# Kernel tuning notes

Measured on AMD Instinct MI355X. Metric: run time of the kernel, lower is better.

The kernel has to match this reference:

```python
"""Hybrid bidirectional encoder layer (Griffin-style parallel gated branches).

Inputs:
  x   (BATCH, SEQ, D_MODEL) float32 residual stream
  mem (BATCH, N_MEM, D_MODEL) float32 fixed memory tokens
  per-layer parameters stacked over a leading DEPTH axis, plus final norm gain.
Output:
  (BATCH, SEQ, D_MODEL) float32

Per layer:
  h += W_out( sig(g_a) * Up_a(GQA(qk-rmsnorm, 2-D axial rotary)) + sig(g_p) * Up_p(MultiScalePool) )
  h += CrossAttn(rmsnorm(h), rmsnorm(mem))
  h += W2 relu(W1 rmsnorm(h))^2
then a final RMSNorm.
"""
import jax, jax.numpy as jnp
from jax import lax
import numpy as np

D_MODEL = 1024
BATCH = 16
SEQ = 2048
DEPTH = 1

N_MEM = 256
GRID_W = 64
HEAD_DIM = 64
N_Q_HEADS = D_MODEL // 128
N_KV_HEADS = N_Q_HEADS // 4
Q_PER_KV = N_Q_HEADS // N_KV_HEADS
ATTN_WIDTH = N_Q_HEADS * HEAD_DIM
KV_WIDTH = N_KV_HEADS * HEAD_DIM
POOL_WINDOWS = (2, 4, 8, 16)
N_POOL_GROUPS = len(POOL_WINDOWS)
POOL_WIDTH = D_MODEL // 2
POOL_GROUP = POOL_WIDTH // N_POOL_GROUPS
N_BRANCHES = 2
IN_WIDTH = ATTN_WIDTH + 2 * KV_WIDTH + POOL_WIDTH + N_BRANCHES * D_MODEL
Q_BLOCK = 128
ROPE_THETA = 10000.0
ROPE_AXIS_DIM = HEAD_DIM // 2
ROPE_FREQS = ROPE_AXIS_DIM // 2
N_X_HEADS = 4
X_HEAD_DIM = D_MODEL // N_X_HEADS
D_FF = 4 * D_MODEL
EPS = 1e-6


def rmsnorm(x, g):
    xf = x.astype(jnp.float32)
    y = xf * lax.rsqrt(jnp.mean(xf * xf, axis=-1, keepdims=True) + EPS)
    return (y * g.astype(jnp.float32)).astype(x.dtype)


def axial_rope_tables(seq_len):
    rows = seq_len // GRID_W
    row = jnp.repeat(jnp.arange(rows), GRID_W)
    col = jnp.tile(jnp.arange(GRID_W), rows)
    inv = ROPE_THETA ** (-jnp.arange(0, ROPE_AXIS_DIM, 2, dtype=jnp.float32) / ROPE_AXIS_DIM)
    ang = jnp.stack([row, col], axis=1).astype(jnp.float32)[:, :, None] * inv
    return jnp.cos(ang)[:, None, :, None, :], jnp.sin(ang)[:, None, :, None, :]


def apply_rope(x, cos, sin):
    b, s, h, _ = x.shape
    xr = x.reshape(b, s, h, 2, 2, ROPE_FREQS).astype(jnp.float32)
    rot = jnp.stack([-xr[..., 1, :], xr[..., 0, :]], axis=-2)
    return (xr * cos + rot * sin).reshape(x.shape).astype(x.dtype)


def gqa_block_attention(q, k, v):
    b, s, kvh, g, hd = q.shape
    nb = s // Q_BLOCK
    qb = q.reshape(b, nb, Q_BLOCK, kvh, g, hd).transpose(1, 0, 2, 3, 4, 5)
    scale = HEAD_DIM ** -0.5

    def one_block(q_blk):
        sc = jnp.einsum('bqkgd,bskd->bkgqs', q_blk, k).astype(jnp.float32) * scale
        p = jax.nn.softmax(sc, axis=-1).astype(v.dtype)
        return jnp.einsum('bkgqs,bskd->bqkgd', p, v)

    o = lax.map(one_block, qb)
    return o.transpose(1, 0, 2, 3, 4, 5).reshape(b, s, kvh * g * hd)


def multiscale_pool(u):
    b, s, ng, c = u.shape
    uf = u.astype(jnp.float32)
    csum = jnp.concatenate([jnp.zeros((b, 1, ng, c), jnp.float32), jnp.cumsum(uf, axis=1)], axis=1)
    t = jnp.arange(s)
    outs = []
    for gi, w in enumerate(POOL_WINDOWS):
        lo = jnp.clip(t - w // 2, 0, s)
        hi = jnp.clip(t + (w - w // 2), 0, s)
        win_sum = csum[:, hi, gi] - csum[:, lo, gi]
        cnt = (hi - lo).astype(jnp.float32)[None, :, None]
        outs.append(win_sum / cnt - uf[:, :, gi])
    return jnp.stack(outs, axis=2).astype(u.dtype)


def setup_inputs(seed: int = 0) -> dict:
    key = jax.random.key(seed)
    ks = jax.random.split(key, 24)
    f32 = jnp.float32

    def w(k, shape, fan_in):
        return jax.random.normal(k, shape, f32) * (fan_in ** -0.5)

    def gain(k, shape):
        return 1.0 + 0.02 * jax.random.normal(k, shape, f32)

    L = DEPTH
    return {
        "x": jax.random.normal(ks[0], (BATCH, SEQ, D_MODEL), f32),
        "mem": jax.random.normal(ks[1], (BATCH, N_MEM, D_MODEL), f32),
        "g_mix": gain(ks[2], (L, D_MODEL)),
        "w_in": w(ks[3], (L, D_MODEL, IN_WIDTH), D_MODEL),
        "b_gate": 0.01 * jax.random.normal(ks[4], (L, N_BRANCHES * D_MODEL), f32),
        "g_q": gain(ks[5], (L, HEAD_DIM)),
        "g_k": gain(ks[6], (L, HEAD_DIM)),
        "w_attn_up": w(ks[7], (L, ATTN_WIDTH, D_MODEL), ATTN_WIDTH),
        "pool_w": w(ks[8], (L, N_POOL_GROUPS, POOL_GROUP, POOL_GROUP), POOL_GROUP),
        "pool_scale": gain(ks[9], (L, POOL_WIDTH)),
        "w_pool_up": w(ks[10], (L, POOL_WIDTH, D_MODEL), POOL_WIDTH),
        "w_out": w(ks[11], (L, D_MODEL, D_MODEL), D_MODEL),
        "g_cross": gain(ks[12], (L, D_MODEL)),
        "g_mem": gain(ks[13], (L, D_MODEL)),
        "w_xq": w(ks[14], (L, D_MODEL, D_MODEL), D_MODEL),
        "w_xkv": w(ks[15], (L, D_MODEL, 2 * D_MODEL), D_MODEL),
        "w_xo": w(ks[16], (L, D_MODEL, D_MODEL), D_MODEL),
        "g_ffn": gain(ks[17], (L, D_MODEL)),
        "w_ff1": w(ks[18], (L, D_MODEL, D_FF), D_MODEL),
        "w_ff2": w(ks[19], (L, D_FF, D_MODEL), D_FF),
        "g_final": gain(ks[20], (D_MODEL,)),
    }


def reference(x, mem, g_mix, w_in, b_gate, g_q, g_k, w_attn_up, pool_w, pool_scale, w_pool_up,
              w_out, g_cross, g_mem, w_xq, w_xkv, w_xo, g_ffn, w_ff1, w_ff2, g_final):
    b, s, d = x.shape
    m_len = mem.shape[1]
    cos, sin = axial_rope_tables(s)
    h = x
    for l in range(DEPTH):
        n1 = rmsnorm(h, g_mix[l])
        proj = n1 @ w_in[l]
        q, k, v, u, gates = jnp.split(
            proj,
            np.cumsum([ATTN_WIDTH, KV_WIDTH, KV_WIDTH, POOL_WIDTH]).tolist(),
            axis=-1)
        q = rmsnorm(q.reshape(b, s, N_Q_HEADS, HEAD_DIM), g_q[l])
        k = rmsnorm(k.reshape(b, s, N_KV_HEADS, HEAD_DIM), g_k[l])
        q = apply_rope(q, cos, sin).reshape(b, s, N_KV_HEADS, Q_PER_KV, HEAD_DIM)
        k = apply_rope(k, cos, sin)
        v = v.reshape(b, s, N_KV_HEADS, HEAD_DIM)
        a = gqa_block_attention(q, k, v) @ w_attn_up[l]
        pooled = multiscale_pool(u.reshape(b, s, N_POOL_GROUPS, POOL_GROUP))
        pm = jnp.einsum('bsgc,gcd->bsgd', pooled, pool_w[l]).reshape(b, s, POOL_WIDTH)
        p = (pm * pool_scale[l]) @ w_pool_up[l]
        gt = jax.nn.sigmoid(gates + b_gate[l])
        g_a, g_p = jnp.split(gt, 2, axis=-1)
        h = h + (g_a * a + g_p * p) @ w_out[l]

        n2 = rmsnorm(h, g_cross[l])
        mn = rmsnorm(mem, g_mem[l])
        xq = (n2 @ w_xq[l]).reshape(b, s, N_X_HEADS, X_HEAD_DIM)
        xk, xv = jnp.split((mn @ w_xkv[l]).reshape(b, m_len, 2, N_X_HEADS, X_HEAD_DIM), 2, axis=2)
        xk, xv = xk[:, :, 0], xv[:, :, 0]
        sc = jnp.einsum('bshd,bmhd->bhsm', xq, xk).astype(jnp.float32) * (X_HEAD_DIM ** -0.5)
        pr = jax.nn.softmax(sc, axis=-1).astype(xv.dtype)
        xo = jnp.einsum('bhsm,bmhd->bshd', pr, xv).reshape(b, s, d)
        h = h + xo @ w_xo[l]

        n3 = rmsnorm(h, g_ffn[l])
        h = h + jnp.square(jax.nn.relu(n3 @ w_ff1[l])) @ w_ff2[l]
    return rmsnorm(h, g_final)
```

## Files before the change

### kernel.hip

```cpp
#include <hip/hip_runtime.h>
#include <hip/hip_cooperative_groups.h>
#include <hip/hip_bf16.h>
#include <cstdio>
#include <cstdint>
#include <cmath>
namespace cg = cooperative_groups;

#ifndef MK_PER_PHASE
#define MK_PER_PHASE 0
#endif

constexpr int DM = 1024, NB = 16, SEQ = 2048, TOK = NB * SEQ, NMEM = 256, MTOK = NB * NMEM;
constexpr int INW = 3328, DFF = 4096;
constexpr float EPS = 1e-6f;
constexpr float LOG2E = 1.4426950408889634f;
constexpr float QSCALE = 0.125f * LOG2E;
constexpr float XSCALE = 0.0625f * LOG2E;

namespace pg8 {
#define PG8_LAS __attribute__((address_space(3)))
typedef unsigned short bf16_t;
typedef short bf16x8 __attribute__((ext_vector_type(8)));
typedef float f32x4 __attribute__((ext_vector_type(4)));
typedef float f32x2 __attribute__((ext_vector_type(2)));
// ... 64 lines not shown
struct EpiP1 {
    static constexpr bool PERM = false, AFTER_DRAIN = false, HAS_MID = false;
    bf16_t *Q, *Kb, *Vb, *U, *Gt, *XK, *XVT; const float *bgate, *gq, *gk, *rope;
    __device__ __forceinline__ void mid(Acc&, const Unit&, int, int, int, int) const {}
    __device__ __forceinline__ void qk_rope(Acc& acc, const Unit& u, int wr, int wc, int fr, int fq, PG8_LAS float* xch, int wid, int bj, const float* gain, float oscale, bf16_t* out, int ldo, int ocol0) const {
#pragma unroll
        for (int ai = 0; ai < 2; ++ai)
#pragma unroll
            for (int m = 0; m < 4; ++m) {
                const f32x4 a = acc[ai][bj][m][0], b = acc[ai][bj][m][1];
                float s = (a[0] * a[0] + a[1] * a[1]) + (a[2] * a[2] + a[3] * a[3]) + (b[0] * b[0] + b[1] * b[1]) + (b[2] * b[2] + b[3] * b[3]);
                s += __shfl_xor(s, 16); s += __shfl_xor(s, 32);
                if (fq == 0) xch[wid * 128 + (ai * 4 + m) * 16 + fr] = s;
            }
        asm volatile("s_waitcnt lgkmcnt(0)" ::: "memory"); __builtin_amdgcn_s_barrier(); PG8_FENCE();
        const int axis = wc & 1;
        const int d0 = axis * 32 + 4 * fq;
        const f32x4 g0 = *(const f32x4*)(gain + d0), g1 = *(const f32x4*)(gain + d0 + 16);
        const int gridrow0 = (u.pm & 7) * 4 + wr;
#pragma unroll
        for (int ai = 0; ai < 2; ++ai)
#pragma unroll
            for (int m = 0; m < 4; ++m) {
                const int xi = (ai * 4 + m) * 16 + fr;
                const float tot = xch[wid * 128 + xi] + xch[(wid ^ 1) * 128 + xi];
                const float rs = __builtin_amdgcn_rsqf(tot * (1.0f / 64.0f) + EPS) ;
                const int pos = axis ? (m * 16 + fr) : (gridrow0 + 2 * ai);
                const f32x4 cs = *(const f32x4*)(rope + pos * 16 + 4 * fq), sn = *(const f32x4*)(rope + 1024 + pos * 16 + 4 * fq);
                const f32x4 x0 = acc[ai][bj][m][0] * rs * g0, x1 = acc[ai][bj][m][1] * rs * g1;
                const f32x4 y0 = (x0 * cs - x1 * sn) * oscale, y1 = (x1 * cs + x0 * sn) * oscale;
                bf16_t* rowp = out + (size_t)(u.pm * BM + ai * HALF + wr * 64 + m * 16 + fr) * ldo + ocol0 + wc * 32 + 4 * fq;
                u32x2 w0, w1; w0.x = pk_bf16(y0[0], y0[1]); w0.y = pk_bf16(y0[2], y0[3]); w1.x = pk_bf16(y1[0], y1[1]); w1.y = pk_bf16(y1[2], y1[3]);
                *(u32x2*)(rowp) = w0; *(u32x2*)(rowp + 16) = w1;
                PG8_FENCE();
            }
        asm volatile("s_waitcnt lgkmcnt(0)" ::: "memory"); __builtin_amdgcn_s_barrier(); PG8_FENCE();
    }
    __device__ __forceinline__ void operator()(Acc& acc, const Unit& u, int wr, int wc, int fr, int fq, PG8_LAS float* xch, int wid) const { PG8_OPAQUE(fr);
        if (u.id == 0) {
            if (u.pn < 2) {
                qk_rope(acc, u, wr, wc, fr, fq, xch, wid, 0, gq, QSCALE, Q, 512, u.pn * 256);
                qk_rope(acc, u, wr, wc, fr, fq, xch, wid, 1, gq, QSCALE, Q, 512, u.pn * 256 + 128);
            } else if (u.pn == 2) {
                qk_rope(acc, u, wr, wc, fr, fq, xch, wid, 0, gk, 1.0f, Kb, 128, 0);
#pragma unroll
                for (int ai = 0; ai < 2; ++ai)
#pragma unroll
                    for (int m = 0; m < 4; ++m) { bf16_t* rowp = Vb + (size_t)(u.pm * BM + ai * HALF + wr * 64 + m * 16 + fr) * 128 + wc * 32 + 4 * fq;
#pragma unroll
                        for (int n = 0; n < 2; ++n) { const f32x4 v = acc[ai][1][m][n]; u32x2 w; w.x = pk_bf16(v[0], v[1]); w.y = pk_bf16(v[2], v[3]); *(u32x2*)(rowp + n * 16) = w; } }
            } else if (u.pn < 5) {
                store_tile_bf16_np(acc, U + (size_t)u.pm * BM * 512 + (u.pn - 3) * 256, 512, wr, wc, fr, fq);
            } else {
                const int gc0 = (u.pn - 5) * 256 + wc * 32 + 4 * fq;
                f32x4 bv[2][2];
#pragma unroll
                for (int bj = 0; bj < 2; ++bj)
#pragma unroll
                    for (int n = 0; n < 2; ++n) bv[bj][n] = *(const f32x4*)(bgate + gc0 + bj * HALF + n * 16);
#pragma unroll
                for (int ai = 0; ai < 2; ++ai)
#pragma unroll
                    for (int m = 0; m < 4; ++m) { bf16_t* rowp = Gt + (size_t)(u.pm * BM + ai * HALF + wr * 64 + m * 16 + fr) * 2048 + gc0;
#pragma unroll
                        for (int bj = 0; bj < 2; ++bj)
#pragma unroll
                            for (int n = 0; n < 2; ++n) { f32x4 z = acc[ai][bj][m][n] + bv[bj][n]; f32x4 s;
#pragma unroll
                                for (int j = 0; j < 4; ++j) { const float zz = fminf(fmaxf(z[j], -30.f), 30.f); s[j] = __builtin_amdgcn_rcpf(1.0f + __builtin_amdgcn_exp2f(-zz * LOG2E)); }
                                u32x2 w; w.x = pk_bf16(s[0], s[1]); w.y = pk_bf16(s[2], s[3]); *(u32x2*)(rowp + bj * HALF + n * 16) = w; }
                        PG8_FENCE(); }
            }
        } else if (u.id == 1) {
            store_tile_bf16_np(acc, XK + (size_t)u.pm * BM * 1024 + u.pn * 256, 1024, wr, wc, fr, fq);
        } else {
            store_tile_bf16_np(acc, XVT + (size_t)u.pm * BM * 4096 + u.pn * 256, 4096, wr, wc, fr, fq);
        }
    }
};

struct EpiMix {
    static constexpr bool PERM = true, AFTER_DRAIN = false, HAS_MID = true;
    const bf16_t* Gt; bf16_t* MIX;
    __device__ __forceinline__ void mid(Acc& acc, const Unit& u, int wr, int wc, int fr, int fq) const { PG8_OPAQUE(fr);
#pragma unroll
        for (int ai = 0; ai < 2; ++ai)
#pragma unroll
            for (int m = 0; m < 4; ++m) { const bf16_t* grow = Gt + (size_t)(u.pm * BM + ai * HALF + wr * 64 + m * 16 + fr) * 2048 + u.pn * 256 + wc * 32 + 8 * fq;
#pragma unroll
                for (int bj = 0; bj < 2; ++bj) { const u32x4 ga = *(const u32x4*)(grow + bj * HALF), gp = *(const u32x4*)(grow + 1024 + bj * HALF);
                    f32x4 r0, r1;
                    r0[0] = bf_lo(ga.x) * __builtin_amdgcn_rcpf(bf_lo(gp.x)); r0[1] = bf_hi(ga.x) * __builtin_amdgcn_rcpf(bf_hi(gp.x));
                    r0[2] = bf_lo(ga.y) * __builtin_amdgcn_rcpf(bf_lo(gp.y)); r0[3] = bf_hi(ga.y) * __builtin_amdgcn_rcpf(bf_hi(gp.y));
                    r1[0] = bf_lo(ga.z) * __builtin_amdgcn_rcpf(bf_lo(gp.z)); r1[1] = bf_hi(ga.z) * __builtin_amdgcn_rcpf(bf_hi(gp.z));
                    r1[2] = bf_lo(ga.w) * __builtin_amdgcn_rcpf(bf_lo(gp.w)); r1[3] = bf_hi(ga.w) * __builtin_amdgcn_rcpf(bf_hi(gp.w));
                    acc[ai][bj][m][0] *= r0; acc[ai][bj][m][1] *= r1; }
                PG8_FENCE(); }
    }
    __device__ __forceinline__ void operator()(Acc& acc, const Unit& u, int wr, int wc, int fr, int fq, PG8_LAS float*, int) const { PG8_OPAQUE(fr);
#pragma unroll
        for (int ai = 0; ai < 2; ++ai)
#pragma unroll
            for (int m = 0; m < 4; ++m) { const size_t ro = (size_t)(u.pm * BM + ai * HALF + wr * 64 + m * 16 + fr); const int co = u.pn * 256 + wc * 32 + 8 * fq;
#pragma unroll
                for (int bj = 0; bj < 2; ++bj) { const u32x4 gp = *(const u32x4*)(Gt + ro * 2048 + 1024 + co + bj * HALF);
                    const f32x4 a = acc[ai][bj][m][0], b = acc[ai][bj][m][1]; u32x4 w;
                    w.x = pk_bf16(a[0] * bf_lo(gp.x), a[1] * bf_hi(gp.x)); w.y = pk_bf16(a[2] * bf_lo(gp.y), a[3] * bf_hi(gp.y));
                    w.z = pk_bf16(b[0] * bf_lo(gp.z), b[1] * bf_hi(gp.z)); w.w = pk_bf16(b[2] * bf_lo(gp.w), b[3] * bf_hi(gp.w));
                    *(u32x4*)(MIX + ro * 1024 + co + bj * HALF) = w; }
                PG8_FENCE(); }
    }
};

template <int MODE> struct EpiRes {
    static constexpr bool PERM = true, AFTER_DRAIN = false, HAS_MID = false;
    const float* basef; bf16_t* HB; float* SS;
    __device__ __forceinline__ void mid(Acc&, const Unit&, int, int, int, int) const {}
    __device__ __forceinline__ void operator()(Acc& acc, const Unit& u, int wr, int wc, int fr, int fq, PG8_LAS float*, int) const {
        const int col0 = u.pn * BM + wc * 32 + 8 * fq;
#pragma unroll
        for (int ai = 0; ai < 2; ++ai)
#pragma unroll
            for (int m = 0; m < 4; ++m) { const size_t row = (size_t)(u.pm * BM + ai * HALF + wr * 64 + m * 16 + fr); const size_t off = row * 1024 + col0; float ss = 0.f;
#pragma unroll
                for (int bj = 0; bj < 2; ++bj) { f32x4 b0, b1;
                    if (MODE == 0) { b0 = *(const f32x4*)(basef + off + bj * HALF); b1 = *(const f32x4*)(basef + off + bj * HALF + 4); }
                    else { const u32x4 w = *(const u32x4*)(HB + off + bj * HALF); b0 = (f32x4){bf_lo(w.x), bf_hi(w.x), bf_lo(w.y), bf_hi(w.y)}; b1 = (f32x4){bf_lo(w.z), bf_hi(w.z), bf_lo(w.w), bf_hi(w.w)}; }
                    const f32x4 h0 = b0 + acc[ai][bj][m][0], h1 = b1 + acc[ai][bj][m][1];
                    ss += (h0[0] * h0[0] + h0[1] * h0[1]) + (h0[2] * h0[2] + h0[3] * h0[3]) + (h1[0] * h1[0] + h1[1] * h1[1]) + (h1[2] * h1[2] + h1[3] * h1[3]);
                    u32x4 o; o.x = pk_bf16(h0[0], h0[1]); o.y = pk_bf16(h0[2], h0[3]); o.z = pk_bf16(h1[0], h1[1]); o.w = pk_bf16(h1[2], h1[3]);
                    *(u32x4*)(HB + off + bj * HALF) = o; }
                ss += __shfl_xor(ss, 16); ss += __shfl_xor(ss, 32);
                if (fq == 0) SS[row * 16 + u.pn * 4 + wc] = ss;
                PG8_FENCE(); }
    }
};

template <int ACT> struct EpiRowScale {
    static constexpr bool PERM = true, AFTER_DRAIN = false, HAS_MID = false;
    const float* SS; bf16_t* O; int ldc; float scale;
    __device__ __forceinline__ void mid(Acc&, const Unit&, int, int, int, int) const {}
    __device__ __forceinline__ void operator()(Acc& acc, const Unit& u, int wr, int wc, int fr, int fq, PG8_LAS float*, int) const { PG8_OPAQUE(fr);
#pragma unroll
        for (int ai = 0; ai < 2; ++ai)
#pragma unroll
            for (int m = 0; m < 4; ++m) { const size_t row = (size_t)(u.pm * BM + ai * HALF + wr * 64 + m * 16 + fr);
                const f32x4 p4 = *(const f32x4*)(SS + row * 16 + 4 * fq); float s = (p4[0] + p4[1]) + (p4[2] + p4[3]); s += __shfl_xor(s, 16); s += __shfl_xor(s, 32);
                const float rs = __builtin_amdgcn_rsqf(s * (1.0f / 1024.0f) + EPS) * scale;
                bf16_t* rowp = O + row * ldc + u.pn * 256 + wc * 32 + 8 * fq;
#pragma unroll
                for (int bj = 0; bj < 2; ++bj) { f32x4 a = acc[ai][bj][m][0] * rs, b = acc[ai][bj][m][1] * rs;
                    if (ACT == 1) {
#pragma unroll
                        for (int j = 0; j < 4; ++j) { const float x = fmaxf(a[j], 0.f), y = fmaxf(b[j], 0.f); a[j] = x * x; b[j] = y * y; } }
                    u32x4 w; w.x = pk_bf16(a[0], a[1]); w.y = pk_bf16(a[2], a[3]); w.z = pk_bf16(b[0], b[1]); w.w = pk_bf16(b[2], b[3]);
                    *(u32x4*)(rowp + bj * HALF) = w; }
                PG8_FENCE(); }
    }
};

struct EpiPlain {
    static constexpr bool PERM = true, AFTER_DRAIN = false, HAS_MID = false;
    bf16_t* O; int ldc;
    __device__ __forceinline__ void mid(Acc&, const Unit&, int, int, int, int) const {}
    __device__ __forceinline__ void operator()(Acc& acc, const Unit& u, int wr, int wc, int fr, int fq, PG8_LAS float*, int) const { PG8_OPAQUE(fr);
#pragma unroll
        for (int ai = 0; ai < 2; ++ai)
#pragma unroll
            for (int m = 0; m < 4; ++m) { bf16_t* rowp = O + (size_t)(u.pm * BM + ai * HALF + wr * 64 + m * 16 + fr) * ldc + u.pn * 256 + wc * 32 + 8 * fq;
#pragma unroll
                for (int bj = 0; bj < 2; ++bj) { const f32x4 a = acc[ai][bj][m][0], b = acc[ai][bj][m][1];
                    u32x4 w; w.x = pk_bf16(a[0], a[1]); w.y = pk_bf16(a[2], a[3]); w.z = pk_bf16(b[0], b[1]); w.w = pk_bf16(b[2], b[3]);
                    *(u32x4*)(rowp + bj * HALF) = w; } }
    }
};

struct EpiSoftmax {
    static constexpr bool PERM = true, AFTER_DRAIN = false, HAS_MID = false;
    bf16_t* P;
    __device__ __forceinline__ void mid(Acc&, const Unit&, int, int, int, int) const {}
    __device__ __forceinline__ void operator()(Acc& acc, const Unit& u, int wr, int wc, int fr, int fq, PG8_LAS float* xch, int) const { PG8_OPAQUE(fr);
        PG8_LAS float* xmax = xch; PG8_LAS float* xsum = xch + 1024;
#pragma unroll
        for (int ai = 0; ai < 2; ++ai)
#pragma unroll
            for (int m = 0; m < 4; ++m) { float mx = -INFINITY;
#pragma unroll
                for (int bj = 0; bj < 2; ++bj)
#pragma unroll
                    for (int n = 0; n < 2; ++n) { const f32x4 v = acc[ai][bj][m][n]; mx = fmaxf(mx, fmaxf(fmaxf(v[0], v[1]), fmaxf(v[2], v[3]))); }
// ... 371 lines not shown
}

constexpr size_t MiB = 1u << 20;
constexpr size_t WS_CTL = 0, CTL_ZERO_BYTES = 16384;
constexpr size_t WS_ROPE = 1 * MiB, WS_SS = 2 * MiB;
constexpr size_t WS_WIN = 4 * MiB, WS_WXKV = 11 * MiB, WS_WCAT = 15 * MiB, WS_WOUT = 17 * MiB, WS_WXQ = 19 * MiB, WS_WXO = 21 * MiB, WS_WFF1 = 23 * MiB, WS_WFF2 = 31 * MiB;
constexpr size_t WS_MN = 40 * MiB, WS_XK = 48 * MiB, WS_XVT = 56 * MiB, WS_HB = 64 * MiB;
constexpr size_t WS_R1 = 128 * MiB;
constexpr size_t WS_R2 = 192 * MiB;
constexpr size_t WS_R3 = 256 * MiB;
constexpr size_t WS_G = 320 * MiB;
constexpr size_t WS_F = 128 * MiB;
constexpr size_t WS_END = 448 * MiB;

constexpr int NWAVES = 8;
constexpr int RING_BYTES = 131072, XCH_OFF = RING_BYTES, MISC_OFF = XCH_OFF + 8192, LDS_BYTES = 147456;
#define GAS __attribute__((address_space(1)))
#define LAS __attribute__((address_space(3)))
typedef unsigned short bf16;
typedef unsigned v4u __attribute__((ext_vector_type(4)));
typedef float f32x4 __attribute__((ext_vector_type(4)));

__device__ __forceinline__ unsigned f2bf(float f) { unsigned u = __builtin_bit_cast(unsigned, f); return (u + 0x7fffu + ((u >> 16) & 1u)) >> 16; }
__device__ __forceinline__ unsigned pk2(float lo, float hi) { return f2bf(lo) | (f2bf(hi) << 16); }
__device__ __forceinline__ float wave_sum(float v) {
#pragma unroll
    for (int o = 1; o < 64; o <<= 1) v += __shfl_xor(v, o);
    return v;
}
#define LDS_WAIT() asm volatile("s_waitcnt lgkmcnt(0)" ::: "memory")

__device__ __forceinline__ void p0_transpose_item(const float* W, int ldw, bf16* WT, int ldt, LAS float* scr, int item, int nblk, int lane, const float* gk) {
    const int kb = item / nblk, nb = item % nblk, k0 = 64 * kb, n0 = 32 * nb;
#pragma unroll 16
    for (int i = 0; i < 32; ++i) { const int kk = 2 * i + (lane >> 5); float v = W[(size_t)(k0 + kk) * ldw + n0 + (lane & 31)]; if (gk) v *= gk[k0 + kk]; scr[kk * 33 + (lane & 31)] = v; }
    LDS_WAIT(); asm volatile("" ::: "memory");
    const int c = lane & 7;
#pragma unroll
    for (int j = 0; j < 4; ++j) { const int n = (lane >> 3) + 8 * j; const LAS float* s = scr + (8 * c) * 33 + n;
        v4u o; o.x = pk2(s[0 * 33], s[1 * 33]); o.y = pk2(s[2 * 33], s[3 * 33]); o.z = pk2(s[4 * 33], s[5 * 33]); o.w = pk2(s[6 * 33], s[7 * 33]);
        *(v4u*)(WT + (size_t)(n0 + n) * ldt + k0 + 8 * c) = o; }
    LDS_WAIT(); asm volatile("" ::: "memory");
}
template <int R> __device__ __forceinline__ void rms_rows_to_bf16(const float* xrow, const float* g, bf16* orow, int lane) {
    const f32x4* gr = (const f32x4*)g + lane;
    f32x4 v[R][4]; float s[R];
#pragma unroll
    for (int r = 0; r < R; ++r) { const f32x4* xr = (const f32x4*)(xrow + (size_t)r * 1024) + lane;
#pragma unroll
        for (int j = 0; j < 4; ++j) v[r][j] = xr[64 * j]; }
#pragma unroll
    for (int r = 0; r < R; ++r) { s[r] = 0.f;
#pragma unroll
        for (int j = 0; j < 4; ++j) s[r] += (v[r][j].x * v[r][j].x + v[r][j].y * v[r][j].y) + (v[r][j].z * v[r][j].z + v[r][j].w * v[r][j].w); }
#pragma unroll
    for (int r = 0; r < R; ++r) { const float rs = 1.0f / sqrtf(wave_sum(s[r]) * (1.f / 1024.f) + EPS);
        unsigned long long* o8 = (unsigned long long*)(orow + (size_t)r * 1024) + lane;
#pragma unroll
        for (int j = 0; j < 4; ++j) { const f32x4 gg = gr[64 * j]; o8[64 * j] = (unsigned long long)pk2(v[r][j].x * rs * gg.x, v[r][j].y * rs * gg.y) | ((unsigned long long)pk2(v[r][j].z * rs * gg.z, v[r][j].w * rs * gg.w) << 32); } }
}

typedef GAS unsigned gu32;
#define RLX_AGENT __ATOMIC_RELAXED, __HIP_MEMORY_SCOPE_AGENT
#define XB_TMO      128
#define XB_XCNT(j)  (256  + 64 * (j))
#define XB_XSUB(j)  (1280 + 64 * (j))
#define XB_XGEN(j)  (2304 + 64 * (j))
#define XB_TOP      3328
#define XB_TOPGEN   3392
#define XCD_BAR_WORDS 3456
#define XB_SPIN_CAP (1u << 18)

__device__ __forceinline__ unsigned xb_ld(unsigned* p)              { return __hip_atomic_load(p, __ATOMIC_RELAXED, __HIP_MEMORY_SCOPE_AGENT); }
__device__ __forceinline__ unsigned xb_add(unsigned* p, unsigned v) { return __hip_atomic_fetch_add(p, v, __ATOMIC_RELAXED, __HIP_MEMORY_SCOPE_AGENT); }
__device__ __forceinline__ unsigned xb_xcc_id() { return (unsigned)__builtin_amdgcn_s_getreg((3 << 11) | 20) & 0xFu; }
// ... 64 lines not shown
    LAS unsigned char* ldsp = (LAS unsigned char*)lds;
    LAS float* xch = (LAS float*)(ldsp + XCH_OFF);
    const int tid = threadIdx.x, lane = tid & 63, wave = __builtin_amdgcn_readfirstlane(tid >> 6);
    const int G = gridDim.x; const int bx = blockIdx.x;
    const int vcu = (G % 8 == 0) ? (bx % 8) * (G / 8) + bx / 8 : bx;
    unsigned char* ws = args.ws;
    const int lo = args.ph_lo, hi = args.ph_hi;
    bf16* Win_t = (bf16*)(ws + WS_WIN); bf16* Wxkv_t = (bf16*)(ws + WS_WXKV); bf16* Wcat_t = (bf16*)(ws + WS_WCAT); bf16* Wout_t = (bf16*)(ws + WS_WOUT);
    bf16* Wxq_t = (bf16*)(ws + WS_WXQ); bf16* Wxo_t = (bf16*)(ws + WS_WXO); bf16* Wff1_t = (bf16*)(ws + WS_WFF1); bf16* Wff2_t = (bf16*)(ws + WS_WFF2);
    float* ROPE = (float*)(ws + WS_ROPE); float* SS = (float*)(ws + WS_SS);
    bf16* MNb = (bf16*)(ws + WS_MN); bf16* XK = (bf16*)(ws + WS_XK); bf16* XVT = (bf16*)(ws + WS_XVT); bf16* HB = (bf16*)(ws + WS_HB);
    bf16* N1 = (bf16*)(ws + WS_R1); bf16* AP = (bf16*)(ws + WS_R1); bf16* Pm = (bf16*)(ws + WS_R1);
    bf16* Qb = (bf16*)(ws + WS_R2); bf16* Kb = (bf16*)(ws + WS_R2 + 32 * MiB); bf16* Vb = (bf16*)(ws + WS_R2 + 40 * MiB); bf16* MIX = (bf16*)(ws + WS_R2); bf16* XO = (bf16*)(ws + WS_R2);
    bf16* Ub = (bf16*)(ws + WS_R3); bf16* XQ = (bf16*)(ws + WS_R3);
    bf16* Gt = (bf16*)(ws + WS_G); bf16* Fb = (bf16*)(ws + WS_F);
    float* OUT = args.out;

    volatile LAS unsigned* MISC = (volatile LAS unsigned*)(ldsp + MISC_OFF);
    if (tid < 32) MISC[tid] = 0u;
    __syncthreads();
    XcdBarrier bar; bar.bar = (unsigned*)(ws + WS_CTL); bar.x = 0; bar.st = nullptr;
    if (!MK_PER_PHASE) bar = xcd_barrier_post((unsigned*)(ws + WS_CTL), MISC + 8);
    if (hi > 1000) cg::this_grid().sync();
#ifndef PHASE_MASK
#define PHASE_MASK 0xFFF
#endif
#define IN(k) (((PHASE_MASK >> (k)) & 1) && lo <= (k) && (k) < hi)
#ifndef REPEAT_MASK
#define REPEAT_MASK 0
#endif
#ifndef EXTRA_SYNCS
#define EXTRA_SYNCS 0
#endif
#define PHASE(k) if (IN(k)) for (int rep_ = 0; rep_ <= ((REPEAT_MASK >> (k)) & 1); ++rep_)
#define REP_SYNC() do { if (rep_) xcd_barrier(bar); } while (0)
#define SEAM(k) do { if (IN(k) && IN((k) + 1)) { xcd_barrier(bar); } } while (0)
    const int gw = vcu * NWAVES + wave, NGW = G * NWAVES;

    PHASE(0) { REP_SYNC();
        LAS float* scr = (LAS float*)(ldsp + wave * 16384);
        constexpr int I0 = 16 * 104, I1 = 16 * 64, I2 = 8 * 32, I3 = 16 * 32, I4 = 16 * 32, I5 = 16 * 32, I6 = 16 * 128, I7 = 64 * 32, IFOLD = 1024;
        constexpr int NITEMS = I0 + I1 + I2 + I3 + I4 + I5 + I6 + I7 + IFOLD;
        for (int it = gw; it < NITEMS; it += NGW) {
            int r = it;
            if (r < IFOLD) {
                const int g = r >> 8, cb = (r >> 4) & 15, nb = r & 15, n = nb * 64 + lane, c0 = cb * 8;
                const float* pw = args.in[I_POOLW] + (size_t)g * 128 * 128 + (size_t)c0 * 128; const float* ps = args.in[I_PSCALE] + g * 128; const float* wp = args.in[I_WPOOL] + (size_t)g * 128 * 1024 + n;
                float a[8];
#pragma unroll
                for (int cc = 0; cc < 8; ++cc) a[cc] = 0.f;
                for (int d0 = 0; d0 < 128; d0 += 16) { float w[16];
#pragma unroll
                    for (int dd = 0; dd < 16; ++dd) w[dd] = wp[(size_t)(d0 + dd) * 1024];
#pragma unroll
                    for (int dd = 0; dd < 16; ++dd) { const float ws_ = w[dd] * ps[d0 + dd];
#pragma unroll
                        for (int cc = 0; cc < 8; ++cc) a[cc] += pw[cc * 128 + d0 + dd] * ws_; } }
                v4u o; o.x = pk2(a[0], a[1]); o.y = pk2(a[2], a[3]); o.z = pk2(a[4], a[5]); o.w = pk2(a[6], a[7]);
                *(v4u*)(Wcat_t + (size_t)n * 1024 + 512 + g * 128 + c0) = o;
                continue; } r -= IFOLD;
            if (r < I0) { p0_transpose_item(args.in[I_WIN], INW, Win_t, 1024, scr, r, 104, lane, nullptr); continue; } r -= I0;
            if (r < I1) { p0_transpose_item(args.in[I_WXKV], 2048, Wxkv_t, 1024, scr, r, 64, lane, nullptr); continue; } r -= I1;
            if (r < I2) { p0_transpose_item(args.in[I_WATTN], 1024, Wcat_t, 1024, scr, r, 32, lane, nullptr); continue; } r -= I2;
            if (r < I3) { p0_transpose_item(args.in[I_WOUT], 1024, Wout_t, 1024, scr, r, 32, lane, nullptr); continue; } r -= I3;
            if (r < I4) { p0_transpose_item(args.in[I_WXQ], 1024, Wxq_t, 1024, scr, r, 32, lane, args.in[I_GCROSS]); continue; } r -= I4;
            if (r < I5) { p0_transpose_item(args.in[I_WXO], 1024, Wxo_t, 1024, scr, r, 32, lane, nullptr); continue; } r -= I5;
            if (r < I6) { p0_transpose_item(args.in[I_WFF1], 4096, Wff1_t, 1024, scr, r, 128, lane, args.in[I_GFFN]); continue; } r -= I6;
            p0_transpose_item(args.in[I_WFF2], 1024, Wff2_t, 4096, scr, r, 32, lane, nullptr);
        }
        {
            const int gt = vcu * NWAVES * 64 + tid;
            if (gt < 1024) { const int pos = gt >> 4, f = gt & 15; const float inv = exp2f(-(float)f * (13.287712379549449f / 16.0f));
                const float ang = (float)pos * inv; float rev = ang * 0.15915494309189535f; rev -= floorf(rev);
                ROPE[gt] = __builtin_amdgcn_cosf(rev); ROPE[1024 + gt] = __builtin_amdgcn_sinf(rev); }
        }
        for (int m4 = gw; m4 < (TOK + MTOK) / 4; m4 += NGW) { const int m = m4 * 4;
            if (m < TOK) rms_rows_to_bf16<4>(args.in[I_X] + (size_t)m * DM, args.in[I_GMIX], N1 + (size_t)m * DM, lane);
            else rms_rows_to_bf16<4>(args.in[I_MEM] + (size_t)(m - TOK) * DM, args.in[I_GMEM], MNb + (size_t)(m - TOK) * DM, lane);
        }
    }
    SEAM(0);

    PHASE(1) { REP_SYNC();
        typedef pg8::ProbP1<(long)WS_R1, (long)WS_WIN, (long)WS_MN, (long)WS_WXKV> P1; P1 S; S.ws = (const char*)ws; S.G = G; S.c = bx; S.K = 1024; S.lda = 1024; S.ldb = 1024; S.mid = -1;
        pg8::EpiP1 E{Qb, Kb, Vb, Ub, Gt, XK, XVT, args.in[I_BGATE], args.in[I_GQ], args.in[I_GK], ROPE};
        pg8::gemm_phase<pg8::EpiP1, P1, true, true>(ldsp, xch, S, E);
    }
    SEAM(1);

    PHASE(2) { REP_SYNC();
        attn_body::attn_phase((char*)lds, (const attn_body::bf16*)Qb, (const attn_body::bf16*)Kb, (const attn_body::bf16*)Vb, (attn_body::bf16*)AP, vcu, G);
        const int grp = lane >> 4, hw = 1 << grp;
        for (int ch = gw; ch < TOK / 16; ch += NGW) {
            const int t0 = ch * 16, s0 = t0 & (SEQ - 1);
            const bf16* ub = Ub + (size_t)(t0 - s0) * 512 + lane * 8;
            float a[8];
#pragma unroll
            for (int j = 0; j < 8; ++j) a[j] = 0.f;
#pragma unroll
            for (int k = 0; k < 16; ++k) { const int r = s0 - hw + k;
                if (k < 2 * hw && r >= 0 && r < SEQ) { const v4u w = *(const v4u*)(ub + (size_t)r * 512);
// ... 122 lines not shown
```

Measured before the change: 1.487 ms.

## Batch epilogue global loads and restructure weight transpose into block-wide tiles

The gate-mix, residual and norm-scale epilogues now issue all of their global loads up front before doing any arithmetic, and several per-row fences are dropped. The aim is to keep more memory requests in flight. Phase 0's weight transposes move from per-wave 64x32 items to workgroup-wide 64x256 tiles with vectorized float4 reads and a shared LDS buffer. The pool-weight fold is split into smaller 4-column items and the loops are unrolled further. The trade-off is higher register pressure in the epilogues and extra workgroup barriers in the transpose.

```diff
diff --git a/kernel.hip b/kernel.hip
--- a/kernel.hip
+++ b/kernel.hip
@@ -120,7 +120,6 @@
                 bf16_t* rowp = out + (size_t)(u.pm * BM + ai * HALF + wr * 64 + m * 16 + fr) * ldo + ocol0 + wc * 32 + 4 * fq;
                 u32x2 w0, w1; w0.x = pk_bf16(y0[0], y0[1]); w0.y = pk_bf16(y0[2], y0[3]); w1.x = pk_bf16(y1[0], y1[1]); w1.y = pk_bf16(y1[2], y1[3]);
                 *(u32x2*)(rowp) = w0; *(u32x2*)(rowp + 16) = w1;
-                PG8_FENCE();
             }
         asm volatile("s_waitcnt lgkmcnt(0)" ::: "memory"); __builtin_amdgcn_s_barrier(); PG8_FENCE();
     }
@@ -172,31 +171,42 @@
     const bf16_t* Gt; bf16_t* MIX;
     __device__ __forceinline__ void mid(Acc& acc, const Unit& u, int wr, int wc, int fr, int fq) const { PG8_OPAQUE(fr);
 #pragma unroll
+        for (int ai = 0; ai < 2; ++ai) {
+            u32x4 ga[4][2], gp[4][2];
+#pragma unroll
+            for (int m = 0; m < 4; ++m) { const bf16_t* grow = Gt + (size_t)(u.pm * BM + ai * HALF + wr * 64 + m * 16 + fr) * 2048 + u.pn * 256 + wc * 32 + 8 * fq;
+#pragma unroll
+                for (int bj = 0; bj < 2; ++bj) { ga[m][bj] = *(const u32x4*)(grow + bj * HALF); gp[m][bj] = *(const u32x4*)(grow + 1024 + bj * HALF); } }
+#pragma unroll
+            for (int m = 0; m < 4; ++m)
+#pragma unroll
+                for (int bj = 0; bj < 2; ++bj) { const u32x4 a = ga[m][bj], p = gp[m][bj];
+                    f32x4 r0, r1;
+                    r0[0] = bf_lo(a.x) * __builtin_amdgcn_rcpf(bf_lo(p.x)); r0[1] = bf_hi(a.x) * __builtin_amdgcn_rcpf(bf_hi(p.x));
+                    r0[2] = bf_lo(a.y) * __builtin_amdgcn_rcpf(bf_lo(p.y)); r0[3] = bf_hi(a.y) * __builtin_amdgcn_rcpf(bf_hi(p.y));
+                    r1[0] = bf_lo(a.z) * __builtin_amdgcn_rcpf(bf_lo(p.z)); r1[1] = bf_hi(a.z) * __builtin_amdgcn_rcpf(bf_hi(p.z));
+                    r1[2] = bf_lo(a.w) * __builtin_amdgcn_rcpf(bf_lo(p.w)); r1[3] = bf_hi(a.w) * __builtin_amdgcn_rcpf(bf_hi(p.w));
+                    acc[ai][bj][m][0] *= r0; acc[ai][bj][m][1] *= r1; }
+            PG8_FENCE(); }
+    }
+    __device__ __forceinline__ void operator()(Acc& acc, const Unit& u, int wr, int wc, int fr, int fq, PG8_LAS float*, int) const { PG8_OPAQUE(fr);
+        u32x4 gp[2][4][2];
+#pragma unroll
         for (int ai = 0; ai < 2; ++ai)
 #pragma unroll
-            for (int m = 0; m < 4; ++m) { const bf16_t* grow = Gt + (size_t)(u.pm * BM + ai * HALF + wr * 64 + m * 16 + fr) * 2048 + u.pn * 256 + wc * 32 + 8 * fq;
-#pragma unroll
-                for (int bj = 0; bj < 2; ++bj) { const u32x4 ga = *(const u32x4*)(grow + bj * HALF), gp = *(const u32x4*)(grow + 1024 + bj * HALF);
-                    f32x4 r0, r1;
-                    r0[0] = bf_lo(ga.x) * __builtin_amdgcn_rcpf(bf_lo(gp.x)); r0[1] = bf_hi(ga.x) * __builtin_amdgcn_rcpf(bf_hi(gp.x));
-                    r0[2] = bf_lo(ga.y) * __builtin_amdgcn_rcpf(bf_lo(gp.y)); r0[3] = bf_hi(ga.y) * __builtin_amdgcn_rcpf(bf_hi(gp.y));
-                    r1[0] = bf_lo(ga.z) * __builtin_amdgcn_rcpf(bf_lo(gp.z)); r1[1] = bf_hi(ga.z) * __builtin_amdgcn_rcpf(bf_hi(gp.z));
-                    r1[2] = bf_lo(ga.w) * __builtin_amdgcn_rcpf(bf_lo(gp.w)); r1[3] = bf_hi(ga.w) * __builtin_amdgcn_rcpf(bf_hi(gp.w));
-                    acc[ai][bj][m][0] *= r0; acc[ai][bj][m][1] *= r1; }
-                PG8_FENCE(); }
-    }
-    __device__ __forceinline__ void operator()(Acc& acc, const Unit& u, int wr, int wc, int fr, int fq, PG8_LAS float*, int) const { PG8_OPAQUE(fr);
+            for (int m = 0; m < 4; ++m) { const bf16_t* grow = Gt + (size_t)(u.pm * BM + ai * HALF + wr * 64 + m * 16 + fr) * 2048 + 1024 + u.pn * 256 + wc * 32 + 8 * fq;
+#pragma unroll
+                for (int bj = 0; bj < 2; ++bj) gp[ai][m][bj] = *(const u32x4*)(grow + bj * HALF); }
 #pragma unroll
         for (int ai = 0; ai < 2; ++ai)
 #pragma unroll
-            for (int m = 0; m < 4; ++m) { const size_t ro = (size_t)(u.pm * BM + ai * HALF + wr * 64 + m * 16 + fr); const int co = u.pn * 256 + wc * 32 + 8 * fq;
-#pragma unroll
-                for (int bj = 0; bj < 2; ++bj) { const u32x4 gp = *(const u32x4*)(Gt + ro * 2048 + 1024 + co + bj * HALF);
+            for (int m = 0; m < 4; ++m) { bf16_t* mrow = MIX + (size_t)(u.pm * BM + ai * HALF + wr * 64 + m * 16 + fr) * 1024 + u.pn * 256 + wc * 32 + 8 * fq;
+#pragma unroll
+                for (int bj = 0; bj < 2; ++bj) { const u32x4 g = gp[ai][m][bj];
                     const f32x4 a = acc[ai][bj][m][0], b = acc[ai][bj][m][1]; u32x4 w;
-                    w.x = pk_bf16(a[0] * bf_lo(gp.x), a[1] * bf_hi(gp.x)); w.y = pk_bf16(a[2] * bf_lo(gp.y), a[3] * bf_hi(gp.y));
-                    w.z = pk_bf16(b[0] * bf_lo(gp.z), b[1] * bf_hi(gp.z)); w.w = pk_bf16(b[2] * bf_lo(gp.w), b[3] * bf_hi(gp.w));
-                    *(u32x4*)(MIX + ro * 1024 + co + bj * HALF) = w; }
-                PG8_FENCE(); }
+                    w.x = pk_bf16(a[0] * bf_lo(g.x), a[1] * bf_hi(g.x)); w.y = pk_bf16(a[2] * bf_lo(g.y), a[3] * bf_hi(g.y));
+                    w.z = pk_bf16(b[0] * bf_lo(g.z), b[1] * bf_hi(g.z)); w.w = pk_bf16(b[2] * bf_lo(g.w), b[3] * bf_hi(g.w));
+                    *(u32x4*)(mrow + bj * HALF) = w; } }
     }
 };
 
@@ -204,23 +214,30 @@
     static constexpr bool PERM = true, AFTER_DRAIN = false, HAS_MID = false;
     const float* basef; bf16_t* HB; float* SS;
     __device__ __forceinline__ void mid(Acc&, const Unit&, int, int, int, int) const {}
-    __device__ __forceinline__ void operator()(Acc& acc, const Unit& u, int wr, int wc, int fr, int fq, PG8_LAS float*, int) const {
+    __device__ __forceinline__ void operator()(Acc& acc, const Unit& u, int wr, int wc, int fr, int fq, PG8_LAS float*, int) const { PG8_OPAQUE(fr);
         const int col0 = u.pn * BM + wc * 32 + 8 * fq;
 #pragma unroll
-        for (int ai = 0; ai < 2; ++ai)
+        for (int ai = 0; ai < 2; ++ai) {
+            f32x4 bf[MODE == 0 ? 4 : 1][2][2]; u32x4 bh[MODE == 1 ? 4 : 1][2];
+#pragma unroll
+            for (int m = 0; m < 4; ++m) { const size_t off = (size_t)(u.pm * BM + ai * HALF + wr * 64 + m * 16 + fr) * 1024 + col0;
+#pragma unroll
+                for (int bj = 0; bj < 2; ++bj) {
+                    if (MODE == 0) { bf[m][bj][0] = *(const f32x4*)(basef + off + bj * HALF); bf[m][bj][1] = *(const f32x4*)(basef + off + bj * HALF + 4); }
+                    else bh[m][bj] = *(const u32x4*)(HB + off + bj * HALF); } }
 #pragma unroll
             for (int m = 0; m < 4; ++m) { const size_t row = (size_t)(u.pm * BM + ai * HALF + wr * 64 + m * 16 + fr); const size_t off = row * 1024 + col0; float ss = 0.f;
 #pragma unroll
                 for (int bj = 0; bj < 2; ++bj) { f32x4 b0, b1;
-                    if (MODE == 0) { b0 = *(const f32x4*)(basef + off + bj * HALF); b1 = *(const f32x4*)(basef + off + bj * HALF + 4); }
-                    else { const u32x4 w = *(const u32x4*)(HB + off + bj * HALF); b0 = (f32x4){bf_lo(w.x), bf_hi(w.x), bf_lo(w.y), bf_hi(w.y)}; b1 = (f32x4){bf_lo(w.z), bf_hi(w.z), bf_lo(w.w), bf_hi(w.w)}; }
+                    if (MODE == 0) { b0 = bf[m][bj][0]; b1 = bf[m][bj][1]; }
+                    else { const u32x4 w = bh[m][bj]; b0 = (f32x4){bf_lo(w.x), bf_hi(w.x), bf_lo(w.y), bf_hi(w.y)}; b1 = (f32x4){bf_lo(w.z), bf_hi(w.z), bf_lo(w.w), bf_hi(w.w)}; }
                     const f32x4 h0 = b0 + acc[ai][bj][m][0], h1 = b1 + acc[ai][bj][m][1];
                     ss += (h0[0] * h0[0] + h0[1] * h0[1]) + (h0[2] * h0[2] + h0[3] * h0[3]) + (h1[0] * h1[0] + h1[1] * h1[1]) + (h1[2] * h1[2] + h1[3] * h1[3]);
                     u32x4 o; o.x = pk_bf16(h0[0], h0[1]); o.y = pk_bf16(h0[2], h0[3]); o.z = pk_bf16(h1[0], h1[1]); o.w = pk_bf16(h1[2], h1[3]);
                     *(u32x4*)(HB + off + bj * HALF) = o; }
                 ss += __shfl_xor(ss, 16); ss += __shfl_xor(ss, 32);
-                if (fq == 0) SS[row * 16 + u.pn * 4 + wc] = ss;
-                PG8_FENCE(); }
+                if (fq == 0) SS[row * 16 + u.pn * 4 + wc] = ss; }
+            PG8_FENCE(); }
     }
 };
 
@@ -229,21 +246,28 @@
     const float* SS; bf16_t* O; int ldc; float scale;
     __device__ __forceinline__ void mid(Acc&, const Unit&, int, int, int, int) const {}
     __device__ __forceinline__ void operator()(Acc& acc, const Unit& u, int wr, int wc, int fr, int fq, PG8_LAS float*, int) const { PG8_OPAQUE(fr);
+        f32x4 p4[2][4]; float rsv[2][4];
 #pragma unroll
         for (int ai = 0; ai < 2; ++ai)
 #pragma unroll
-            for (int m = 0; m < 4; ++m) { const size_t row = (size_t)(u.pm * BM + ai * HALF + wr * 64 + m * 16 + fr);
-                const f32x4 p4 = *(const f32x4*)(SS + row * 16 + 4 * fq); float s = (p4[0] + p4[1]) + (p4[2] + p4[3]); s += __shfl_xor(s, 16); s += __shfl_xor(s, 32);
-                const float rs = __builtin_amdgcn_rsqf(s * (1.0f / 1024.0f) + EPS) * scale;
-                bf16_t* rowp = O + row * ldc + u.pn * 256 + wc * 32 + 8 * fq;
+            for (int m = 0; m < 4; ++m) p4[ai][m] = *(const f32x4*)(SS + (size_t)(u.pm * BM + ai * HALF + wr * 64 + m * 16 + fr) * 16 + 4 * fq);
+#pragma unroll
+        for (int ai = 0; ai < 2; ++ai)
+#pragma unroll
+            for (int m = 0; m < 4; ++m) { const f32x4 q = p4[ai][m]; float s = (q[0] + q[1]) + (q[2] + q[3]); s += __shfl_xor(s, 16); s += __shfl_xor(s, 32);
+                rsv[ai][m] = __builtin_amdgcn_rsqf(s * (1.0f / 1024.0f) + EPS) * scale; }
+#pragma unroll
+        for (int ai = 0; ai < 2; ++ai)
+#pragma unroll
+            for (int m = 0; m < 4; ++m) { const float rs = rsv[ai][m];
+                bf16_t* rowp = O + (size_t)(u.pm * BM + ai * HALF + wr * 64 + m * 16 + fr) * ldc + u.pn * 256 + wc * 32 + 8 * fq;
 #pragma unroll
                 for (int bj = 0; bj < 2; ++bj) { f32x4 a = acc[ai][bj][m][0] * rs, b = acc[ai][bj][m][1] * rs;
                     if (ACT == 1) {
 #pragma unroll
                         for (int j = 0; j < 4; ++j) { const float x = fmaxf(a[j], 0.f), y = fmaxf(b[j], 0.f); a[j] = x * x; b[j] = y * y; } }
                     u32x4 w; w.x = pk_bf16(a[0], a[1]); w.y = pk_bf16(a[2], a[3]); w.z = pk_bf16(b[0], b[1]); w.w = pk_bf16(b[2], b[3]);
-                    *(u32x4*)(rowp + bj * HALF) = w; }
-                PG8_FENCE(); }
+                    *(u32x4*)(rowp + bj * HALF) = w; } }
     }
 };
 
@@ -681,7 +705,7 @@
 
 __device__ __forceinline__ void p0_transpose_item(const float* W, int ldw, bf16* WT, int ldt, LAS float* scr, int item, int nblk, int lane, const float* gk) {
     const int kb = item / nblk, nb = item % nblk, k0 = 64 * kb, n0 = 32 * nb;
-#pragma unroll 16
+#pragma unroll
     for (int i = 0; i < 32; ++i) { const int kk = 2 * i + (lane >> 5); float v = W[(size_t)(k0 + kk) * ldw + n0 + (lane & 31)]; if (gk) v *= gk[k0 + kk]; scr[kk * 33 + (lane & 31)] = v; }
     LDS_WAIT(); asm volatile("" ::: "memory");
     const int c = lane & 7;
@@ -690,6 +714,22 @@
         v4u o; o.x = pk2(s[0 * 33], s[1 * 33]); o.y = pk2(s[2 * 33], s[3 * 33]); o.z = pk2(s[4 * 33], s[5 * 33]); o.w = pk2(s[6 * 33], s[7 * 33]);
         *(v4u*)(WT + (size_t)(n0 + n) * ldt + k0 + 8 * c) = o; }
     LDS_WAIT(); asm volatile("" ::: "memory");
+}
+__device__ __forceinline__ void p0_transpose_block(const float* W, int ldw, bf16* WT, int ldt, LAS float* T, int k0, int n0, int tid, const float* gk) {
+    f32x4 v[8];
+#pragma unroll
+    for (int i = 0; i < 8; ++i) { const int row = (tid >> 6) + 8 * i; v[i] = *(const f32x4*)(W + (size_t)(k0 + row) * ldw + n0 + (tid & 63) * 4); }
+    if (gk) {
+#pragma unroll
+        for (int i = 0; i < 8; ++i) v[i] = v[i] * gk[k0 + (tid >> 6) + 8 * i]; }
+#pragma unroll
+    for (int i = 0; i < 8; ++i) { LAS float* d = T + ((tid >> 6) + 8 * i) * 257 + (tid & 63) * 4; d[0] = v[i].x; d[1] = v[i].y; d[2] = v[i].z; d[3] = v[i].w; }
+    LDS_WAIT(); __builtin_amdgcn_s_barrier(); asm volatile("" ::: "memory");
+#pragma unroll
+    for (int j = 0; j < 4; ++j) { const int p = tid + 512 * j, n = p >> 3, c = p & 7; const LAS float* s = T + (8 * c) * 257 + n;
+        v4u o; o.x = pk2(s[0 * 257], s[1 * 257]); o.y = pk2(s[2 * 257], s[3 * 257]); o.z = pk2(s[4 * 257], s[5 * 257]); o.w = pk2(s[6 * 257], s[7 * 257]);
+        *(v4u*)(WT + (size_t)(n0 + n) * ldt + k0 + 8 * c) = o; }
+    LDS_WAIT(); __builtin_amdgcn_s_barrier(); asm volatile("" ::: "memory");
 }
 template <int R> __device__ __forceinline__ void rms_rows_to_bf16(const float* xrow, const float* g, bf16* orow, int lane) {
     const f32x4* gr = (const f32x4*)g + lane;
@@ -820,41 +860,42 @@
 #ifndef EXTRA_SYNCS
 #define EXTRA_SYNCS 0
 #endif
-#define PHASE(k) if (IN(k)) for (int rep_ = 0; rep_ <= ((REPEAT_MASK >> (k)) & 1); ++rep_)
+#define PHASE(k) if (IN(k)) _Pragma("unroll") for (int rep_ = 0; rep_ <= ((REPEAT_MASK >> (k)) & 1); ++rep_)
 #define REP_SYNC() do { if (rep_) xcd_barrier(bar); } while (0)
 #define SEAM(k) do { if (IN(k) && IN((k) + 1)) { xcd_barrier(bar); } } while (0)
     const int gw = vcu * NWAVES + wave, NGW = G * NWAVES;
 
     PHASE(0) { REP_SYNC();
-        LAS float* scr = (LAS float*)(ldsp + wave * 16384);
-        constexpr int I0 = 16 * 104, I1 = 16 * 64, I2 = 8 * 32, I3 = 16 * 32, I4 = 16 * 32, I5 = 16 * 32, I6 = 16 * 128, I7 = 64 * 32, IFOLD = 1024;
-        constexpr int NITEMS = I0 + I1 + I2 + I3 + I4 + I5 + I6 + I7 + IFOLD;
-        for (int it = gw; it < NITEMS; it += NGW) {
-            int r = it;
-            if (r < IFOLD) {
-                const int g = r >> 8, cb = (r >> 4) & 15, nb = r & 15, n = nb * 64 + lane, c0 = cb * 8;
+        {
+            LAS float* T = (LAS float*)ldsp;
+            constexpr int B0 = 16 * 13, B1 = 16 * 8, B2 = 8 * 4, B3 = 16 * 4, B4 = 16 * 4, B5 = 16 * 4, B6 = 16 * 16, B7 = 64 * 4;
+            constexpr int NBLK = B0 + B1 + B2 + B3 + B4 + B5 + B6 + B7;
+            for (int bi = vcu; bi < NBLK; bi += G) {
+                int r = bi;
+                if (r < B0) { p0_transpose_block(args.in[I_WIN], INW, Win_t, 1024, T, (r / 13) * 64, (r % 13) * 256, tid, nullptr); continue; } r -= B0;
+                if (r < B1) { p0_transpose_block(args.in[I_WXKV], 2048, Wxkv_t, 1024, T, (r >> 3) * 64, (r & 7) * 256, tid, nullptr); continue; } r -= B1;
+                if (r < B2) { p0_transpose_block(args.in[I_WATTN], 1024, Wcat_t, 1024, T, (r >> 2) * 64, (r & 3) * 256, tid, nullptr); continue; } r -= B2;
+                if (r < B3) { p0_transpose_block(args.in[I_WOUT], 1024, Wout_t, 1024, T, (r >> 2) * 64, (r & 3) * 256, tid, nullptr); continue; } r -= B3;
+                if (r < B4) { p0_transpose_block(args.in[I_WXQ], 1024, Wxq_t, 1024, T, (r >> 2) * 64, (r & 3) * 256, tid, args.in[I_GCROSS]); continue; } r -= B4;
+                if (r < B5) { p0_transpose_block(args.in[I_WXO], 1024, Wxo_t, 1024, T, (r >> 2) * 64, (r & 3) * 256, tid, nullptr); continue; } r -= B5;
+                if (r < B6) { p0_transpose_block(args.in[I_WFF1], 4096, Wff1_t, 1024, T, (r >> 4) * 64, (r & 15) * 256, tid, args.in[I_GFFN]); continue; } r -= B6;
+                p0_transpose_block(args.in[I_WFF2], 1024, Wff2_t, 4096, T, (r >> 2) * 64, (r & 3) * 256, tid, nullptr);
+            }
+        }
+        for (int r = gw; r < 2048; r += NGW) {
+                const int g = r >> 9, cb = (r >> 4) & 31, nb = r & 15, n = nb * 64 + lane, c0 = cb * 4;
                 const float* pw = args.in[I_POOLW] + (size_t)g * 128 * 128 + (size_t)c0 * 128; const float* ps = args.in[I_PSCALE] + g * 128; const float* wp = args.in[I_WPOOL] + (size_t)g * 128 * 1024 + n;
-                float a[8];
-#pragma unroll
-                for (int cc = 0; cc < 8; ++cc) a[cc] = 0.f;
-                for (int d0 = 0; d0 < 128; d0 += 16) { float w[16];
-#pragma unroll
-                    for (int dd = 0; dd < 16; ++dd) w[dd] = wp[(size_t)(d0 + dd) * 1024];
-#pragma unroll
-                    for (int dd = 0; dd < 16; ++dd) { const float ws_ = w[dd] * ps[d0 + dd];
-#pragma unroll
-                        for (int cc = 0; cc < 8; ++cc) a[cc] += pw[cc * 128 + d0 + dd] * ws_; } }
-                v4u o; o.x = pk2(a[0], a[1]); o.y = pk2(a[2], a[3]); o.z = pk2(a[4], a[5]); o.w = pk2(a[6], a[7]);
-                *(v4u*)(Wcat_t + (size_t)n * 1024 + 512 + g * 128 + c0) = o;
-                continue; } r -= IFOLD;
-            if (r < I0) { p0_transpose_item(args.in[I_WIN], INW, Win_t, 1024, scr, r, 104, lane, nullptr); continue; } r -= I0;
-            if (r < I1) { p0_transpose_item(args.in[I_WXKV], 2048, Wxkv_t, 1024, scr, r, 64, lane, nullptr); continue; } r -= I1;
-            if (r < I2) { p0_transpose_item(args.in[I_WATTN], 1024, Wcat_t, 1024, scr, r, 32, lane, nullptr); continue; } r -= I2;
-            if (r < I3) { p0_transpose_item(args.in[I_WOUT], 1024, Wout_t, 1024, scr, r, 32, lane, nullptr); continue; } r -= I3;
-            if (r < I4) { p0_transpose_item(args.in[I_WXQ], 1024, Wxq_t, 1024, scr, r, 32, lane, args.in[I_GCROSS]); continue; } r -= I4;
-            if (r < I5) { p0_transpose_item(args.in[I_WXO], 1024, Wxo_t, 1024, scr, r, 32, lane, nullptr); continue; } r -= I5;
-            if (r < I6) { p0_transpose_item(args.in[I_WFF1], 4096, Wff1_t, 1024, scr, r, 128, lane, args.in[I_GFFN]); continue; } r -= I6;
-            p0_transpose_item(args.in[I_WFF2], 1024, Wff2_t, 4096, scr, r, 32, lane, nullptr);
+                float a[4];
+#pragma unroll
+                for (int cc = 0; cc < 4; ++cc) a[cc] = 0.f;
+                for (int d0 = 0; d0 < 128; d0 += 32) { float w[32];
+#pragma unroll
+                    for (int dd = 0; dd < 32; ++dd) w[dd] = wp[(size_t)(d0 + dd) * 1024];
+#pragma unroll
+                    for (int dd = 0; dd < 32; ++dd) { const float ws_ = w[dd] * ps[d0 + dd];
+#pragma unroll
+                        for (int cc = 0; cc < 4; ++cc) a[cc] += pw[cc * 128 + d0 + dd] * ws_; } }
+                *(unsigned long long*)(Wcat_t + (size_t)n * 1024 + 512 + g * 128 + c0) = (unsigned long long)pk2(a[0], a[1]) | ((unsigned long long)pk2(a[2], a[3]) << 32);
         }
         {
             const int gt = vcu * NWAVES * 64 + tid;
```

After: 1.456 ms. 1.02x faster.
